# Performance work log

Hardware: AMD Instinct MI355X
Metric: run time of the kernel (lower is better)

## Reference

```python
"""One conditioned hybrid decoder layer: parallel stick-breaking attention and multi-head latent attention branches.

Inputs:
  x          (BATCH, SEQ, D_MODEL) float32 residual stream
  c          (BATCH, D_MODEL) float32 per-sequence conditioning vector
  positions  (BATCH, SEQ) int32 token positions (rotary phase of the MLA branch)
  per-layer parameters stacked on a leading DEPTH axis, final norm gain (D_MODEL,)
Output:
  (BATCH, SEQ, D_MODEL) final-RMSNormed residual stream.

Per layer: h = adaLN(RMSNorm(x), c); one combined input projection of h is split into
stick-breaking q/k/v + SiLU gate, MLA q-latent / kv-latent / shared rotary key + SiLU gate,
and two per-channel sigmoid merge gates. Each branch output is SiLU-gated, projected to
D_MODEL, the two branches are merged by their sigmoid gates, passed through one output
projection and added to the residual through the adaLN gate.
"""
import math
import jax, jax.numpy as jnp
from jax import lax
import numpy as np

D_MODEL = 1024
BATCH = 4
SEQ = 4096
DEPTH = 1

SB_HEADS = 8
SB_HEAD_DIM = 64
SB_WIDTH = SB_HEADS * SB_HEAD_DIM
MLA_HEADS = 8
MLA_NOPE_DIM = 64
MLA_ROPE_DIM = 32
MLA_V_DIM = 64
MLA_Q_RANK = 384
MLA_KV_RANK = 256
MLA_WIDTH = MLA_HEADS * MLA_V_DIM
MLA_QK_DIM = MLA_NOPE_DIM + MLA_ROPE_DIM

Q_BLOCK = 128
ROPE_BASE = 10000.0
EPS = 1e-6

SPLITS = (SB_WIDTH, SB_WIDTH, SB_WIDTH, SB_WIDTH,
          MLA_Q_RANK, MLA_KV_RANK, MLA_ROPE_DIM, MLA_WIDTH,
          D_MODEL, D_MODEL)
IN_WIDTH = int(sum(SPLITS))
SPLIT_POINTS = tuple(int(v) for v in np.cumsum(SPLITS)[:-1])


def rmsnorm(x, g):
    xf = x.astype(jnp.float32)
    y = xf * lax.rsqrt(jnp.mean(xf * xf, axis=-1, keepdims=True) + EPS)
    return (y * g.astype(jnp.float32)).astype(x.dtype)


def rope(x, positions):
    r = x.shape[-1]
    inv_freq = ROPE_BASE ** (-jnp.arange(0, r, 2, dtype=jnp.float32) / r)
    ang = positions.astype(jnp.float32)[:, :, None, None] * inv_freq
    cos, sin = jnp.cos(ang), jnp.sin(ang)
    xf = x.astype(jnp.float32)
    x1, x2 = xf[..., : r // 2], xf[..., r // 2:]
    return jnp.concatenate([x1 * cos - x2 * sin, x1 * sin + x2 * cos], axis=-1)


def to_blocks(t):
    b, h, s, d = t.shape
    return t.reshape(b, h, s // Q_BLOCK, Q_BLOCK, d).transpose(2, 0, 1, 3, 4)


def from_blocks(t):
    n, b, h, q, d = t.shape
    return t.transpose(1, 2, 0, 3, 4).reshape(b, h, n * q, d)


def stick_breaking_attention(q, k, v):
    s_len = k.shape[2]
    scale = 1.0 / math.sqrt(q.shape[-1])
    key_idx = jnp.arange(s_len)

    def block(args):
        qb, i = args
        z = jnp.einsum('bhqd,bhkd->bhqk', qb, k) * scale
        q_idx = i * Q_BLOCK + jnp.arange(Q_BLOCK)
        strict = key_idx[None, :] < q_idx[:, None]
        log_one_minus = jnp.where(strict, jax.nn.log_sigmoid(-z), 0.0)
        suffix = lax.cumsum(log_one_minus, axis=3, reverse=True) - log_one_minus
        w = jnp.where(strict, jnp.exp(jax.nn.log_sigmoid(z) + suffix), 0.0)
        return jnp.einsum('bhqk,bhkd->bhqd', w, v)

    n_blk = s_len // Q_BLOCK
    out = lax.map(block, (to_blocks(q), jnp.arange(n_blk)))
    return from_blocks(out)


def latent_attention(q_nope, q_pe, k_nope, k_pe, v):
    s_len = k_nope.shape[2]
    scale = 1.0 / math.sqrt(MLA_QK_DIM)
    key_idx = jnp.arange(s_len)

    def block(args):
        qn, qp, i = args
        sc = (jnp.einsum('bhqd,bhkd->bhqk', qn, k_nope)
              + jnp.einsum('bhqr,bkr->bhqk', qp, k_pe)) * scale
        q_idx = i * Q_BLOCK + jnp.arange(Q_BLOCK)
        causal = key_idx[None, :] <= q_idx[:, None]
        p = jax.nn.softmax(jnp.where(causal, sc, -jnp.inf), axis=-1)
        return jnp.einsum('bhqk,bhkd->bhqd', p, v)

    n_blk = s_len // Q_BLOCK
    out = lax.map(block, (to_blocks(q_nope), to_blocks(q_pe), jnp.arange(n_blk)))
    return from_blocks(out)


def split_heads(t, h):
    b, s, w = t.shape
    return t.reshape(b, s, h, w // h).transpose(0, 2, 1, 3)


def merge_heads(t):
    b, h, s, d = t.shape
    return t.transpose(0, 2, 1, 3).reshape(b, s, h * d)


def setup_inputs(seed: int = 0) -> dict:
    key = jax.random.key(seed)
    ks = jax.random.split(key, 16)
    f32 = jnp.float32

    def nrm(k, shape, fan_in, mult=1.0):
        return jax.random.normal(k, shape, f32) * (mult * fan_in ** -0.5)

    x = jax.random.normal(ks[0], (BATCH, SEQ, D_MODEL), f32)
    c = jax.random.normal(ks[1], (BATCH, D_MODEL), f32)
    positions = jnp.broadcast_to(jnp.arange(SEQ, dtype=jnp.int32), (BATCH, SEQ))
    w_ada = nrm(ks[2], (DEPTH, D_MODEL, 3 * D_MODEL), D_MODEL, 0.2)
    b_ada = jax.random.normal(ks[3], (DEPTH, 3 * D_MODEL), f32) * 0.02
    norm_gain = 1.0 + 0.02 * jax.random.normal(ks[4], (DEPTH, D_MODEL), f32)
    w_in = nrm(ks[5], (DEPTH, D_MODEL, IN_WIDTH), D_MODEL)
    q_norm_gain = 1.0 + 0.02 * jax.random.normal(ks[6], (DEPTH, MLA_Q_RANK), f32)
    w_uq = nrm(ks[7], (DEPTH, MLA_Q_RANK, MLA_HEADS * MLA_QK_DIM), MLA_Q_RANK)
    kv_norm_gain = 1.0 + 0.02 * jax.random.normal(ks[8], (DEPTH, MLA_KV_RANK), f32)
    w_ukv = nrm(ks[9], (DEPTH, MLA_KV_RANK, MLA_HEADS * (MLA_NOPE_DIM + MLA_V_DIM)), MLA_KV_RANK)
    w_branch_a = nrm(ks[10], (DEPTH, SB_WIDTH, D_MODEL), SB_WIDTH)
    w_branch_b = nrm(ks[11], (DEPTH, MLA_WIDTH, D_MODEL), MLA_WIDTH)
    w_out = nrm(ks[12], (DEPTH, D_MODEL, D_MODEL), D_MODEL)
    final_norm_gain = 1.0 + 0.02 * jax.random.normal(ks[13], (D_MODEL,), f32)
    return {"x": x, "c": c, "positions": positions, "w_ada": w_ada, "b_ada": b_ada,
            "norm_gain": norm_gain, "w_in": w_in, "q_norm_gain": q_norm_gain, "w_uq": w_uq,
            "kv_norm_gain": kv_norm_gain, "w_ukv": w_ukv, "w_branch_a": w_branch_a,
            "w_branch_b": w_branch_b, "w_out": w_out, "final_norm_gain": final_norm_gain}


def reference(x, c, positions, w_ada, b_ada, norm_gain, w_in, q_norm_gain, w_uq,
              kv_norm_gain, w_ukv, w_branch_a, w_branch_b, w_out, final_norm_gain):
    b, s, _ = x.shape
    f32 = jnp.float32
    for l in range(DEPTH):
        mod = c @ w_ada[l] + b_ada[l]
        shift, scale, gate = jnp.split(mod, 3, axis=-1)
        h = rmsnorm(x, norm_gain[l]) * (1.0 + scale[:, None, :]) + shift[:, None, :]

        proj = h @ w_in[l]
        (sb_q, sb_k, sb_v, sb_z, c_q, c_kv, k_rot, mla_z, g_a, g_b) = jnp.split(proj, SPLIT_POINTS, axis=-1)

        o_a = stick_breaking_attention(split_heads(sb_q, SB_HEADS).astype(f32),
                                       split_heads(sb_k, SB_HEADS).astype(f32),
                                       split_heads(sb_v, SB_HEADS).astype(f32))
        o_a = merge_heads(o_a).astype(x.dtype)
        y_a = (o_a * jax.nn.silu(sb_z)) @ w_branch_a[l]

        q = (rmsnorm(c_q, q_norm_gain[l]) @ w_uq[l]).reshape(b, s, MLA_HEADS, MLA_QK_DIM)
        q_nope = q[..., :MLA_NOPE_DIM].astype(f32)
        q_pe = rope(q[..., MLA_NOPE_DIM:], positions)
        kv = (rmsnorm(c_kv, kv_norm_gain[l]) @ w_ukv[l]).reshape(b, s, MLA_HEADS, MLA_NOPE_DIM + MLA_V_DIM)
        k_nope = kv[..., :MLA_NOPE_DIM].astype(f32)
        v_b = kv[..., MLA_NOPE_DIM:].astype(f32)
        k_pe = rope(k_rot[:, :, None, :], positions)[:, :, 0, :]
        o_b = latent_attention(q_nope.transpose(0, 2, 1, 3), q_pe.transpose(0, 2, 1, 3),
                               k_nope.transpose(0, 2, 1, 3), k_pe, v_b.transpose(0, 2, 1, 3))
        o_b = merge_heads(o_b).astype(x.dtype)
        y_b = (o_b * jax.nn.silu(mla_z)) @ w_branch_b[l]

        merged = jax.nn.sigmoid(g_a) * y_a + jax.nn.sigmoid(g_b) * y_b
        x = x + gate[:, None, :] * (merged @ w_out[l])
    return rmsnorm(x, final_norm_gain)
```

## Files before the change

kernel.hip:

```cpp
#include <hip/hip_runtime.h>
#include <hip/hip_cooperative_groups.h>
#include <stdint.h>
#include <stdio.h>
namespace cg = cooperative_groups;
#ifndef PROBE_DUP
#define PROBE_DUP 0
#endif

#define DI __device__ __forceinline__
typedef unsigned short bf16_t;
typedef __attribute__((ext_vector_type(8))) short bf16x8;
typedef __attribute__((ext_vector_type(4))) short s16x4;
typedef __attribute__((ext_vector_type(16))) float f32x16;
typedef __attribute__((ext_vector_type(2))) float f32x2;
typedef __attribute__((ext_vector_type(2))) __bf16 bf16x2v;
typedef __attribute__((ext_vector_type(4))) unsigned u32x4;
typedef __attribute__((ext_vector_type(2))) unsigned u32x2;
typedef __attribute__((ext_vector_type(4))) float f32x4;
#define MFMA(a, b, c) __builtin_amdgcn_mfma_f32_32x32x16_bf16((a), (b), (c), 0, 0, 0)

constexpr int NTOK = 16384, SEQL = 4096, DM = 1024;
constexpr int INW = 5280, INWP = 5376;
constexpr int NTHREADS = 512;
constexpr float LOG2E = 1.4426950408889634f;
constexpr float QS_SCALE = 0.125f * 1.4426950408889634f;
constexpr float QM_SCALE = 1.4426950408889634f / 9.797958971132712f;
constexpr float EPSN = 1e-6f;

constexpr int XCD_BAR_WORDS_C = 3456;
constexpr size_t al256(size_t v) { return (v + 255) & ~(size_t)255; }
constexpr size_t OFF_counter = 0;
constexpr size_t OFF_bar = OFF_counter + al256(256);
constexpr size_t OFF_MOD = OFF_bar + al256(XCD_BAR_WORDS_C * 4);
constexpr size_t OFF_ROPE = OFF_MOD + al256(4 * 3072 * 4 * 4);
constexpr size_t OFF_SSQ = OFF_ROPE + al256((size_t)NTOK * 32 * 4);
constexpr size_t OFF_Hb = OFF_SSQ + al256((size_t)2 * NTOK * 4);
constexpr size_t OFF_Qmla = OFF_Hb + al256((size_t)NTOK * 1024 * 2);
constexpr size_t OFF_WuqT = OFF_Qmla + al256((size_t)NTOK * 768 * 2);
constexpr size_t OFF_WukvT = OFF_WuqT + al256((size_t)768 * 384 * 2);
constexpr size_t OFF_WaT = OFF_WukvT + al256((size_t)1024 * 256 * 2);
constexpr size_t OFF_WbT = OFF_WaT + al256((size_t)1024 * 512 * 2);
constexpr size_t OFF_WoT = OFF_WbT + al256((size_t)1024 * 512 * 2);
constexpr size_t OFF_Qsb = OFF_WoT + al256((size_t)1024 * 1024 * 2);
constexpr size_t OFF_Ksb = OFF_Qsb + al256((size_t)NTOK * 512 * 2);
constexpr size_t OFF_VTsb = OFF_Ksb + al256((size_t)NTOK * 512 * 2);
constexpr size_t OFF_Zsb = OFF_VTsb + al256((size_t)NTOK * 512 * 2);
constexpr size_t OFF_OAg = OFF_Zsb + al256((size_t)NTOK * 512 * 2);
constexpr size_t OFF_OBg = OFF_OAg + al256((size_t)NTOK * 512 * 2);
constexpr size_t OFF_Zmla = OFF_OBg + al256((size_t)NTOK * 512 * 2);
constexpr size_t OFF_KPE = OFF_Zmla + al256((size_t)NTOK * 512 * 2);
constexpr size_t OFF_Knope = OFF_KPE + al256((size_t)NTOK * 32 * 2);
constexpr size_t OFF_VTmla = OFF_Knope + al256((size_t)NTOK * 512 * 2);
constexpr size_t WS_NEED = OFF_VTmla + al256((size_t)NTOK * 512 * 2);
struct Params {
  const float *x, *c; const int* pos;
  const float *w_ada, *b_ada, *norm_gain, *w_in, *q_gain, *w_uq, *kv_gain, *w_ukv, *w_a, *w_b, *w_out, *fgain;
  float* out;
  char* ws;
  DI int* counter() const { return (int*)(ws + OFF_counter); }
  DI unsigned* bar() const { return (unsigned*)(ws + OFF_bar); }
  DI float* MOD() const { return (float*)(ws + OFF_MOD); }
  DI float* ROPE() const { return (float*)(ws + OFF_ROPE); }
  DI float* SSQ() const { return (float*)(ws + OFF_SSQ); }
  DI bf16_t* Hb() const { return (bf16_t*)(ws + OFF_Hb); }
  DI bf16_t* Qmla() const { return (bf16_t*)(ws + OFF_Qmla); }
  DI bf16_t* WuqT() const { return (bf16_t*)(ws + OFF_WuqT); }
  DI bf16_t* WukvT() const { return (bf16_t*)(ws + OFF_WukvT); }
  DI bf16_t* WaT() const { return (bf16_t*)(ws + OFF_WaT); }
  DI bf16_t* WbT() const { return (bf16_t*)(ws + OFF_WbT); }
  DI bf16_t* WoT() const { return (bf16_t*)(ws + OFF_WoT); }
  DI bf16_t* Qsb() const { return (bf16_t*)(ws + OFF_Qsb); }
  DI bf16_t* Ksb() const { return (bf16_t*)(ws + OFF_Ksb); }
  DI bf16_t* VTsb() const { return (bf16_t*)(ws + OFF_VTsb); }
  DI bf16_t* Zsb() const { return (bf16_t*)(ws + OFF_Zsb); }
  DI bf16_t* OAg() const { return (bf16_t*)(ws + OFF_OAg); }
  DI bf16_t* OBg() const { return (bf16_t*)(ws + OFF_OBg); }
  DI bf16_t* Zmla() const { return (bf16_t*)(ws + OFF_Zmla); }
  DI bf16_t* KPE() const { return (bf16_t*)(ws + OFF_KPE); }
  DI bf16_t* Knope() const { return (bf16_t*)(ws + OFF_Knope); }
  DI bf16_t* VTmla() const { return (bf16_t*)(ws + OFF_VTmla); }
  DI bf16_t* MERGED() const { return Hb(); }
  DI bf16_t* WinT() const { return Qmla(); }
  DI bf16_t* CQ() const { return OAg(); }
  DI bf16_t* CKV() const { return OBg(); }
  DI bf16_t* GA() const { return (bf16_t*)out; }
  DI bf16_t* GB() const { return (bf16_t*)out + (size_t)NTOK * 1024; }
};


__device__ const float c_invfreq[16] = {
  1.0f, 0.5623413251903491f, 0.31622776601683794f, 0.1778279410038923f, 0.1f, 0.05623413251903491f, 0.03162277660168379f,
  0.01778279410038923f, 0.01f, 0.005623413251903491f, 0.0031622776601683794f, 0.001778279410038923f, 0.001f,
  0.0005623413251903491f, 0.00031622776601683794f, 0.0001778279410038923f};

DI unsigned pk2(float a, float b) { f32x2 v = {a, b}; bf16x2v r = __builtin_convertvector(v, bf16x2v); return __builtin_bit_cast(unsigned, r); }
DI bf16_t tobf(float a) { return (bf16_t)(pk2(a, 0.f) & 0xffffu); }
DI float bf2f(unsigned short u) { return __uint_as_float(((unsigned)u) << 16); }
DI bf16x8 pack8(float a0, float a1, float a2, float a3, float a4, float a5, float a6, float a7) {
  u32x4 p; p[0] = pk2(a0, a1); p[1] = pk2(a2, a3); p[2] = pk2(a4, a5); p[3] = pk2(a6, a7);
  return __builtin_bit_cast(bf16x8, p);
}
DI int crow(int reg, int h) { return (reg & 3) + 8 * (reg >> 2) + 4 * h; }
DI int opaque_tid() { int t = threadIdx.x; asm volatile("" : "+v"(t)); return t; }
DI float half_max(float v) {
  unsigned u = __float_as_uint(v);
  auto r = __builtin_amdgcn_permlane32_swap(u, u, false, false);
  return fmaxf(__uint_as_float(r[0]), __uint_as_float(r[1]));
}
DI float half_sum(float v) {
  unsigned u = __float_as_uint(v);
  auto r = __builtin_amdgcn_permlane32_swap(u, u, false, false);
  return __uint_as_float(r[0]) + __uint_as_float(r[1]);
}
DI float sigmoidf_fast(float v) { return __builtin_amdgcn_rcpf(1.f + __builtin_amdgcn_exp2f(-v * LOG2E)); }
DI float siluf_fast(float v) { return v * sigmoidf_fast(v); }

#define XB_TMO      128
#define XB_XCNT(j)  (256  + 64 * (j))
#define XB_XSUB(j)  (1280 + 64 * (j))
#define XB_XGEN(j)  (2304 + 64 * (j))
#define XB_TOP      3328
#define XB_TOPGEN   3392
#define XCD_BAR_WORDS 3456
#define XB_SPIN_CAP (1u << 18)
#define LAS __attribute__((address_space(3)))
DI unsigned xb_ld(unsigned* p)              { return __hip_atomic_load(p, __ATOMIC_RELAXED, __HIP_MEMORY_SCOPE_AGENT); }
DI unsigned xb_add(unsigned* p, unsigned v) { return __hip_atomic_fetch_add(p, v, __ATOMIC_RELAXED, __HIP_MEMORY_SCOPE_AGENT); }
DI unsigned xb_xcc_id() { return (unsigned)__builtin_amdgcn_s_getreg((3 << 11) | 20) & 0xFu; }
#define XB_SPIN(cond, bar) do { unsigned _sp = 0; while (cond) { __builtin_amdgcn_s_sleep(1); \
    if ((++_sp & 255u) == 0u) { if (xb_ld(&(bar)[XB_TMO])) break; if (_sp > XB_SPIN_CAP) { atomicAdd(&(bar)[XB_TMO], 1u); break; } } } } while (0)
struct XcdBarrier { unsigned* bar; unsigned x; volatile LAS unsigned* st; };
DI XcdBarrier xcd_barrier_post(unsigned* bar, volatile LAS unsigned* st) {
  XcdBarrier b; b.bar = bar; b.x = xb_xcc_id(); b.st = st;
  if (threadIdx.x == 0) (void)xb_add(&bar[XB_XCNT(b.x)], 1u);
  return b;
}
DI void xcd_barrier_complete(unsigned* bar, unsigned x, unsigned& nloc, unsigned& nx) {
  const unsigned G = gridDim.x * gridDim.y * gridDim.z;
  unsigned sum, cnt, mine, sp = 0u;
  for (;;) {
    sum = 0u; cnt = 0u; mine = 0u;
#pragma unroll
    for (unsigned j = 0; j < 16; ++j) { const unsigned c = xb_ld(&bar[XB_XCNT(j)]); sum += c; cnt += (c > 0u) ? 1u : 0u; mine = (j == x) ? c : mine; }
    if (sum == G) break;
    __builtin_amdgcn_s_sleep(1);
    if ((++sp & 255u) == 0u) { if (xb_ld(&bar[XB_TMO])) break; if (sp > XB_SPIN_CAP) { atomicAdd(&bar[XB_TMO], 1u); break; } }
  }
  nloc = mine > 0u ? mine : 1u; nx = cnt > 0u ? cnt : 1u;
}
DI void xcd_barrier(unsigned* bar_, volatile LAS unsigned* st_) {
  XcdBarrier b; b.bar = bar_; b.st = st_; b.x = 0;
  asm volatile("s_waitcnt vmcnt(0)" ::: "memory");
  __syncthreads();
  if (threadIdx.x == 0) {
    unsigned* bar = b.bar;
    b.x = xb_xcc_id();
    __builtin_amdgcn_s_waitcnt(0);
    unsigned nloc = b.st[0], nx = b.st[1];
    if (nloc == 0u) { xcd_barrier_complete(bar, b.x, nloc, nx); b.st[0] = nloc; b.st[1] = nx; }
    const unsigned old = xb_add(&bar[XB_XSUB(b.x)], 1u);
    const unsigned gen = old / nloc;
    if (old + 1u == (gen + 1u) * nloc) {
      __builtin_amdgcn_fence(__ATOMIC_RELEASE, "agent");
      asm volatile("s_waitcnt vmcnt(0)" ::: "memory");
      const unsigned og = xb_add(&bar[XB_TOP], 1u);
      const unsigned tg = og / nx;
      if (og + 1u == (tg + 1u) * nx) xb_add(&bar[XB_TOPGEN], 1u);
      else XB_SPIN(xb_ld(&bar[XB_TOPGEN]) == tg, bar);
      __builtin_amdgcn_fence(__ATOMIC_ACQUIRE, "agent");
      xb_add(&bar[XB_XGEN(b.x)], 1u);
      asm volatile("s_waitcnt vmcnt(0)" ::: "memory");
    } else {
      XB_SPIN(xb_ld(&bar[XB_XGEN(b.x)]) == gen, bar);
      __builtin_amdgcn_fence(__ATOMIC_ACQUIRE, "agent");
      asm volatile("s_waitcnt vmcnt(0)" ::: "memory");
    }
  }
  __syncthreads();
}

constexpr int GSTR = 72;
constexpr int GBUF = 128 * GSTR;
constexpr int SMEM_BYTES = 131072 + 4096;

constexpr int G8_HT = 128 * 64;
DI int lds_byte(int r, int c) { const int st = (r >> 4) * 2 + (c >> 5), rr = r & 15, cc = c & 31, ob = rr * 64 + cc * 2; return st * 1024 + (ob ^ (((ob >> 9) & 1) << 5)); }
DI void stage_rc(int b, int& R, int& C) { const int st = b / 1024, sb = b % 1024, swz = sb ^ (((sb >> 9) & 1) << 5); R = (st >> 1) * 16 + swz / 64; C = (st & 1) * 32 + (swz % 64) / 2; }

DI void gemm8_tile(const bf16_t* __restrict__ A, const bf16_t* __restrict__ Bt, const int K, bf16_t* shm, f32x4 (&acc)[2][2][4][2]) {
  const int tid = opaque_tid();
  const int wid = tid >> 6, lane = tid & 63, wr = wid >> 2, wc = wid & 3, fr = lane & 15, fq = lane >> 4;
  const int swz = (fr * 64 + fq * 16) ^ ((fr >> 3) << 5);
  const char* aRd = (const char*)shm + swz + wr * 8192;
  const char* bRd = (const char*)shm + 65536 + swz + wc * 4096;
  int sr0, sc0, sr1, sc1;
  stage_rc(tid * 16, sr0, sc0);
  stage_rc(tid * 16 + 8192, sr1, sc1);
  const unsigned so0 = (unsigned)(sr0 * K + sc0) * 2u, so1 = (unsigned)(sr1 * K + sc1) * 2u;
  char* const stw = (char*)shm + __builtin_amdgcn_readfirstlane(tid & ~63) * 16;
  const char* const Ab = (const char*)A;
  const char* const Bb = (const char*)Bt;
#define SA(b, h) (((b) * 2 + (h)) * 16384)
#define SB(b, h) ((4 + (b) * 2 + (h)) * 16384)
#define STAGE(P, BASE, br, kt) do { const char* g_ = (BASE) + ((long)(br) * K + (long)(kt) * 64) * 2;                        \
    __builtin_amdgcn_global_load_lds((const unsigned*)(g_ + so0), (unsigned*)(stw + (P)), 16, 0, 0);                          \
    __builtin_amdgcn_global_load_lds((const unsigned*)(g_ + so1), (unsigned*)(stw + (P) + 8192), 16, 0, 0); } while (0)
#define LDA(dst, b, h) _Pragma("unroll") for (int m = 0; m < 4; ++m) _Pragma("unroll") for (int k = 0; k < 2; ++k) \
    dst[m][k] = *reinterpret_cast<const bf16x8*>(aRd + ((b) * 2 + (h)) * 16384 + (m * 2 + k) * 1024)
#define LDB(dst, b, h) _Pragma("unroll") for (int n = 0; n < 2; ++n) _Pragma("unroll") for (int k = 0; k < 2; ++k) \
    dst[n][k] = *reinterpret_cast<const bf16x8*>(bRd + ((b) * 2 + (h)) * 16384 + (n * 2 + k) * 1024)
#define MMA(ai, bj, At_, Bt_) do { __builtin_amdgcn_s_setprio(1);                                                          \
    _Pragma("unroll") for (int m = 0; m < 4; ++m) _Pragma("unroll") for (int n = 0; n < 2; ++n) _Pragma("unroll") for (int k = 0; k < 2; ++k) \
      acc[ai][bj][m][n] = __builtin_amdgcn_mfma_f32_16x16x32_bf16(At_[m][k], Bt_[n][k], acc[ai][bj][m][n], 0, 0, 0);       \
    __builtin_amdgcn_s_setprio(0); } while (0)
#define WAIT_V(n) asm volatile("s_waitcnt vmcnt(" #n ")" ::: "memory")
#define WAIT_L(n) asm volatile("s_waitcnt lgkmcnt(" #n ")" ::: "memory")
#define BAR __builtin_amdgcn_s_barrier()
#define SCHED __builtin_amdgcn_sched_barrier(0)
  bf16x8 At[4][2], B0[2][2], B1[2][2];
  const int nt = K / 64;
  WAIT_V(0);
  STAGE(SB(0, 0), Bb, 0, 0); STAGE(SA(0, 0), Ab, 0, 0);
  STAGE(SB(0, 1), Bb, 128, 0); STAGE(SA(0, 1), Ab, 128, 0);
  if (wr == 1) BAR;
  WAIT_V(4); BAR;
  STAGE(SB(1, 0), Bb, 0, 1); STAGE(SA(1, 0), Ab, 0, 1); STAGE(SB(1, 1), Bb, 128, 1);
  WAIT_V(6); BAR;
  for (int t = 0; t < nt - 2; t += 2) {
    LDB(B0, 0, 0); SCHED; LDA(At, 0, 0); STAGE(SA(1, 1), Ab, 128, t + 1);
    WAIT_L(8); BAR; WAIT_L(0); MMA(0, 0, At, B0); BAR; SCHED;
    LDB(B1, 0, 1); STAGE(SB(0, 0), Bb, 0, t + 2);
    BAR; WAIT_L(0); MMA(0, 1, At, B1); BAR;
    LDA(At, 0, 1); STAGE(SA(0, 0), Ab, 0, t + 2);
    BAR; WAIT_L(0); MMA(1, 0, At, B0); BAR; SCHED;
    STAGE(SB(0, 1), Bb, 128, t + 2);
// ... 144 lines not shown
        a0 += wv[kk] * p.c[kb + kk]; a1 += wv[kk] * p.c[1024 + kb + kk]; a2 += wv[kk] * p.c[2048 + kb + kk]; a3 += wv[kk] * p.c[3072 + kb + kk];
      }
      float* red = (float*)smem + half * 1024;
      red[(kgp * 4 + 0) * 32 + col] = a0; red[(kgp * 4 + 1) * 32 + col] = a1; red[(kgp * 4 + 2) * 32 + col] = a2; red[(kgp * 4 + 3) * 32 + col] = a3;
      __syncthreads();
      if (tid < 128) {
        const int b = tid >> 5, cc = tid & 31;
        float s = (kq == 0) ? p.b_ada[n0 + cc] : 0.f;
#pragma unroll
        for (int g = 0; g < 8; ++g) s += red[(g * 4 + b) * 32 + cc];
        p.MOD()[(size_t)(b * 3072 + n0 + cc) * 4 + kq] = s;
      }
      __syncthreads();
      continue;
    }
    v -= U_MOD;
    if (v < U_WIN) { wconv_unit(p.w_in, INW, 1024, p.WinT(), nullptr, v >> 4, v & 15, 1, tile, tid); continue; }
    v -= U_WIN;
    if (v < U_WUQ) { wconv_unit(p.w_uq, 768, 384, p.WuqT(), p.q_gain, v / 6, v % 6, 0, tile, tid); continue; }
    v -= U_WUQ;
    if (v < U_WUKV) { wconv_unit(p.w_ukv, 1024, 256, p.WukvT(), p.kv_gain, v >> 2, v & 3, 0, tile, tid); continue; }
    v -= U_WUKV;
    if (v < U_WA) { wconv_unit(p.w_a, 1024, 512, p.WaT(), nullptr, v >> 3, v & 7, 0, tile, tid); continue; }
    v -= U_WA;
    if (v < U_WB) { wconv_unit(p.w_b, 1024, 512, p.WbT(), nullptr, v >> 3, v & 7, 0, tile, tid); continue; }
    v -= U_WB;
    if (v < U_WO) { wconv_unit(p.w_out, 1024, 1024, p.WoT(), nullptr, v >> 4, v & 15, 0, tile, tid); continue; }
    v -= U_WO;
    {
      const int idx = v * 256 + tid, tok = idx >> 4, i = idx & 15;
      const float ang = (float)p.pos[tok] * c_invfreq[i];
      double t = (double)ang * 0.15915494309189535;
      t -= rint(t);
      const float tf = (float)t;
      p.ROPE()[(size_t)tok * 32 + i] = __builtin_amdgcn_cosf(tf);
      p.ROPE()[(size_t)tok * 32 + 16 + i] = __builtin_amdgcn_sinf(tf);
    }
  }
}

DI float mod_get(const float* MOD, int b, int n) { const float4 q = *(const float4*)(MOD + (size_t)(b * 3072 + n) * 4); return (q.x + q.y) + (q.z + q.w); }

DI void phase_h(const Params& p, char* smem) {
  const int tid = opaque_tid(), lane = tid & 63, w = tid >> 6;
  float* gs = (float*)smem;
  float* sh = gs + 1024;
  const int xq = blockIdx.x & 7, lb = blockIdx.x >> 3, nlb = gridDim.x >> 3;
  const bool xmap = (gridDim.x & 7) == 0;
  for (int rgi = xmap ? lb : (int)blockIdx.x; rgi < (xmap ? 32 : NTOK / 64); rgi += (xmap ? nlb : (int)gridDim.x)) {
    const int rg = xmap ? (32 * xq + rgi) : rgi;
    const int b = (rg * 64) >> 12;
    __syncthreads();
#pragma unroll
    for (int i = 0; i < 2; ++i) {
      const int k = tid + 512 * i;
      gs[k] = p.norm_gain[k] * (1.f + mod_get(p.MOD(), b, 1024 + k));
      sh[k] = mod_get(p.MOD(), b, k);
    }
    __syncthreads();
#pragma unroll 2
    for (int rr = 0; rr < 8; ++rr) {
      const int row = rg * 64 + w * 8 + rr;
      const float* xr = p.x + (size_t)row * DM;
      float4 v[4];
      float ss = 0.f;
#pragma unroll
      for (int i = 0; i < 2; ++i) {
        const int e = 8 * (lane + 64 * i);
        v[2 * i] = *(const float4*)(xr + e);
        v[2 * i + 1] = *(const float4*)(xr + e + 4);
        ss += v[2 * i].x * v[2 * i].x + v[2 * i].y * v[2 * i].y + v[2 * i].z * v[2 * i].z + v[2 * i].w * v[2 * i].w;
        ss += v[2 * i + 1].x * v[2 * i + 1].x + v[2 * i + 1].y * v[2 * i + 1].y + v[2 * i + 1].z * v[2 * i + 1].z + v[2 * i + 1].w * v[2 * i + 1].w;
      }
#pragma unroll
      for (int o = 32; o >= 1; o >>= 1) ss += __shfl_xor(ss, o);
      const float rn = __builtin_amdgcn_rsqf(ss * (1.f / DM) + EPSN);
#pragma unroll
      for (int i = 0; i < 2; ++i) {
        const int e = 8 * (lane + 64 * i);
        const float4 g0 = *(const float4*)(gs + e), g1 = *(const float4*)(gs + e + 4);
        const float4 s0 = *(const float4*)(sh + e), s1 = *(const float4*)(sh + e + 4);
        *(bf16x8*)(p.Hb() + (size_t)row * DM + e) =
            pack8(v[2 * i].x * rn * g0.x + s0.x, v[2 * i].y * rn * g0.y + s0.y, v[2 * i].z * rn * g0.z + s0.z, v[2 * i].w * rn * g0.w + s0.w,
                  v[2 * i + 1].x * rn * g1.x + s1.x, v[2 * i + 1].y * rn * g1.y + s1.y, v[2 * i + 1].z * rn * g1.z + s1.z, v[2 * i + 1].w * rn * g1.w + s1.w);
      }
    }
  }
  __syncthreads();
}

DI void g1_epi(const Params& p, const float* sC, const int m0, const int n0, const int ct, const bool do_ssq) {
    if (ct < 4) {
      epi_rows(sC, [&](int, int row, int cc, const float (&v)[8]) {
        float o[8];
#pragma unroll
        for (int j = 0; j < 8; ++j) o[j] = v[j] * QS_SCALE;
        store8(p.Qsb() + (size_t)(m0 + row) * 512 + n0 + cc, o); });
    } else if (ct < 8) {
      epi_rows(sC, [&](int, int row, int cc, const float (&v)[8]) { store8(p.Ksb() + (size_t)(m0 + row) * 512 + n0 - 512 + cc, v); });
    } else if (ct < 12) {
      epi_vt(sC, p.VTsb(), m0, (n0 - 1024) >> 6, 0, 7);
    } else if (ct < 16) {
      epi_rows(sC, [&](int, int row, int cc, const float (&v)[8]) {
        float o[8];
#pragma unroll
        for (int j = 0; j < 8; ++j) o[j] = siluf_fast(v[j]);
        store8(p.Zsb() + (size_t)(m0 + row) * 512 + n0 - 1536 + cc, o); });
    } else if (ct < 19) {
      epi_rows(sC, [&](int, int row, int cc, const float (&v)[8]) {
        store8(p.CQ() + (size_t)(m0 + row) * 384 + n0 - 2048 + cc, v);
        float q = 0.f;
#pragma unroll
        for (int j = 0; j < 8; ++j) q += v[j] * v[j];
        q += __shfl_xor(q, 1); q += __shfl_xor(q, 2); q += __shfl_xor(q, 4); q += __shfl_xor(q, 8);
        if (do_ssq && (threadIdx.x & 15) == 0) atomicAdd(p.SSQ() + m0 + row, q); });
    } else if (ct < 21) {
      epi_rows(sC, [&](int, int row, int cc, const float (&v)[8]) {
        store8(p.CKV() + (size_t)(m0 + row) * 256 + n0 - 2432 + cc, v);
        float q = 0.f;
#pragma unroll
        for (int j = 0; j < 8; ++j) q += v[j] * v[j];
        q += __shfl_xor(q, 1); q += __shfl_xor(q, 2); q += __shfl_xor(q, 4); q += __shfl_xor(q, 8);
        if (do_ssq && (threadIdx.x & 15) == 0) atomicAdd(p.SSQ() + NTOK + m0 + row, q); });
    } else if (ct < 25) {
      epi_rows(sC, [&](int, int row, int cc, const float (&v)[8]) {
        float o[8];
#pragma unroll
        for (int j = 0; j < 8; ++j) o[j] = siluf_fast(v[j]);
        store8(p.Zmla() + (size_t)(m0 + row) * 512 + n0 - 2688 + cc, o); });
    } else if (ct < 33) {
      epi_rows(sC, [&](int, int row, int cc, const float (&v)[8]) {
        float o[8];
#pragma unroll
        for (int j = 0; j < 8; ++j) o[j] = sigmoidf_fast(v[j]);
        store8(p.GA() + (size_t)(m0 + row) * 1024 + n0 - 3200 + cc, o); });
    } else if (ct < 41) {
      epi_rows(sC, [&](int, int row, int cc, const float (&v)[8]) {
        float o[8];
#pragma unroll
        for (int j = 0; j < 8; ++j) o[j] = sigmoidf_fast(v[j]);
        store8(p.GB() + (size_t)(m0 + row) * 1024 + n0 - 4224 + cc, o); });
    } else {
      epi_rows(sC, [&](int, int row, int cc, const float (&v)[8]) {
        if (cc < 32) {
          float o[8];
#pragma unroll
          for (int j = 0; j < 8; ++j) o[j] = v[j];
          rope8(sC, p.ROPE(), m0 + row, row, cc, o);
          store8(p.KPE() + (size_t)(m0 + row) * 32 + cc, o);
        } });
    }
}

DI void phase_g1(const Params& p, char* smem, bool do_ssq = true) {
  bf16_t* shm = (bf16_t*)smem;
  float* sC = (float*)smem;
  constexpr int NCT = INWP / 256;
  const int xq = blockIdx.x & 7, lb = blockIdx.x >> 3, nlb = gridDim.x >> 3;
  const bool xmap = (gridDim.x & 7) == 0;
  for (int t = xmap ? lb : (int)blockIdx.x; t < (xmap ? 8 * NCT : 64 * NCT); t += (xmap ? nlb : (int)gridDim.x)) {
    int rt, ct2;
    if (xmap) { ct2 = t >> 3; rt = 8 * xq + (t & 7); } else { rt = t / NCT; ct2 = t % NCT; }
    const int m0 = rt * 256, n0 = ct2 * 256;
    f32x4 acc[2][2][4][2];
    zero_acc8(acc);
    gemm8_tile(p.Hb() + (size_t)m0 * DM, p.WinT() + (size_t)n0 * DM, DM, shm, acc);
#pragma unroll
    for (int ai = 0; ai < 2; ++ai)
#pragma unroll
      for (int bj = 0; bj < 2; ++bj) {
        __syncthreads();
        accq_to_lds(acc[ai][bj], sC);
        __syncthreads();
        g1_epi(p, sC, m0 + ai * 128, n0 + bj * 128, ct2 * 2 + bj, do_ssq);
      }
    __syncthreads();
  }
}

DI void g2_epi_q(const Params& p, const float* sC, const float* rsq, const int m0, const int n0) {
  epi_rows(sC, [&](int, int row, int cc, const float (&v)[8]) {
    const int col = n0 + cc;
    float o[8];
#pragma unroll
    for (int j = 0; j < 8; ++j) o[j] = v[j];
    if (((col >> 5) % 3) == 2) rope8(sC, p.ROPE(), m0 + row, row, cc, o);
    const float sc = rsq[row] * QM_SCALE;
#pragma unroll
    for (int j = 0; j < 8; ++j) o[j] *= sc;
    store8(p.Qmla() + (size_t)(m0 + row) * 768 + col, o);
  });
}
DI void g2_epi_kv(const Params& p, const float* sC, const float* rsq, const int m0, const int head) {
  epi_rows(sC, [&](int, int row, int cc, const float (&v)[8]) {
    if (cc < 64) {
      const float sc = rsq[row];
      float o[8];
#pragma unroll
      for (int j = 0; j < 8; ++j) o[j] = v[j] * sc;
      store8(p.Knope() + (size_t)(m0 + row) * 512 + head * 64 + cc, o);
    } });
  const int b = m0 >> 12, s0 = m0 & 4095;
  for (int c = opaque_tid(); c < 1024; c += 512) {
    const int col = c & 63, rc = c >> 6;
    float v[8];
#pragma unroll
    for (int j = 0; j < 8; ++j) v[j] = sC[(rc * 8 + j) * CSTR + 64 + col] * rsq[rc * 8 + j];
    store8(p.VTmla() + ((size_t)((b * 8 + head) * 64 + col)) * SEQL + s0 + rc * 8, v);
  }
}

DI void phase_g2(const Params& p, char* smem) {
  bf16_t* shm = (bf16_t*)smem;
  float* sC = (float*)smem;
  float* rs = (float*)(smem + 131072);
  const int xq = blockIdx.x & 7, lb = blockIdx.x >> 3, nlb = gridDim.x >> 3;
  const bool xmap = (gridDim.x & 7) == 0;
  for (int tt = xmap ? lb : (int)blockIdx.x; tt < (xmap ? 56 : 448); tt += (xmap ? nlb : (int)gridDim.x)) {
    bool isq; int rt, ct;
    if (xmap) { isq = tt < 24; const int v2 = isq ? tt : tt - 24; rt = 8 * xq + (v2 & 7); ct = v2 >> 3; }
    else { isq = tt < 192; const int v2 = isq ? tt : tt - 192; rt = isq ? v2 / 3 : v2 >> 2; ct = isq ? v2 % 3 : v2 & 3; }
    const int m0 = rt * 256, n0 = ct * 256;
    f32x4 acc[2][2][4][2];
    zero_acc8(acc);
    if (isq) {
      if (threadIdx.x < 256) rs[threadIdx.x] = __builtin_amdgcn_rsqf(p.SSQ()[m0 + threadIdx.x] * (1.f / 384.f) + EPSN);
      gemm8_tile(p.CQ() + (size_t)m0 * 384, p.WuqT() + (size_t)n0 * 384, 384, shm, acc);
#pragma unroll
      for (int ai = 0; ai < 2; ++ai)
#pragma unroll
        for (int bj = 0; bj < 2; ++bj) {
          __syncthreads();
          accq_to_lds(acc[ai][bj], sC);
          __syncthreads();
          g2_epi_q(p, sC, rs + ai * 128, m0 + ai * 128, n0 + bj * 128);
        }
    } else {
      if (threadIdx.x < 256) rs[threadIdx.x] = __builtin_amdgcn_rsqf(p.SSQ()[NTOK + m0 + threadIdx.x] * (1.f / 256.f) + EPSN);
      gemm8_tile(p.CKV() + (size_t)m0 * 256, p.WukvT() + (size_t)n0 * 256, 256, shm, acc);
#pragma unroll
      for (int ai = 0; ai < 2; ++ai)
#pragma unroll
        for (int bj = 0; bj < 2; ++bj) {
          __syncthreads();
          accq_to_lds(acc[ai][bj], sC);
          __syncthreads();
          g2_epi_kv(p, sC, rs + ai * 128, m0 + ai * 128, ct * 2 + bj);
        }
    }
    __syncthreads();
  }
}

constexpr int VSTR = 68;

template <bool MLA>
DI void attn_item(const Params& p, int b, int h, int qb, char* smem) {
  constexpr int DK = MLA ? 96 : 64;
  constexpr int KSTR = MLA ? 104 : 72;
  constexpr int NKS = DK / 16;
  bf16_t* sK = (bf16_t*)smem;
  bf16_t* sV = sK + 2 * 64 * KSTR;
  const int tid = threadIdx.x, lane = tid & 63, w = tid >> 6, r = lane & 31, hh = lane >> 5;
  const int tokb = b * SEQL;
  const int tok0 = tokb + qb * 256;
  const int qw = qb * 256 + w * 32;

  bf16x8 qf[NKS];
  {
    const bf16_t* qptr = MLA ? (p.Qmla() + (size_t)(tok0 + w * 32 + r) * 768 + h * 96 + hh * 8) : (p.Qsb() + (size_t)(tok0 + w * 32 + r) * 512 + h * 64 + hh * 8);
#pragma unroll
    for (int ks = 0; ks < NKS; ++ks) qf[ks] = *(const bf16x8*)(qptr + ks * 16);
  }
  bf16x8 tf[2];
  if (!MLA) {
#pragma unroll
    for (int st = 0; st < 2; ++st)
#pragma unroll
      for (int e = 0; e < 8; ++e) { const int j = 16 * st + 8 * (e >> 2) + 4 * hh + (e & 3); tf[st][e] = (j >= r) ? (short)0x3F80 : (short)0; }
  }

  f32x16 oacc[2];
#pragma unroll
  for (int i = 0; i < 16; ++i) { oacc[0][i] = 0.f; oacc[1][i] = 0.f; }
  float carry = 0.f;
  float mrun = 0.f, lrun = 0.f;

  const bf16_t* Kg = MLA ? p.Knope() : p.Ksb();
  const bf16_t* VTg = (MLA ? p.VTmla() : p.VTsb()) + (size_t)((b * 8 + h) * 64) * SEQL;
  const int nt = 4 * qb + 4;

  uint4 xk0, xv0, xp, yk0, yv0, yp;
  xp = make_uint4(0, 0, 0, 0); yp = xp;
  const int prow = tid >> 3, pch = tid & 7;
  const bf16_t* kgp = Kg + (size_t)(tokb + prow) * 512 + h * 64 + pch * 8;
  const bf16_t* vgp = VTg + (size_t)prow * SEQL + pch * 8;
  const bf16_t* pgp = p.KPE() + (size_t)(tokb + ((tid & 255) >> 2)) * 32 + (tid & 3) * 8;
#define ATT_GLOAD(P, kt_)                                                          \
  {                                                                                \
    const int kt__ = (kt_);                                                        \
    P##k0 = *(const uint4*)(kgp + (size_t)(kt__ * 64) * 512);                      \
    P##v0 = *(const uint4*)(vgp + kt__ * 64);                                      \
    if (MLA && tid < 256) P##p = *(const uint4*)(pgp + (size_t)(kt__ * 64) * 32);  \
  }
#define ATT_SWRITE(P, buf_)                                                        \
  {                                                                                \
    bf16_t* dK = sK + (buf_) * 64 * KSTR;                                          \
    bf16_t* dV = sV + (buf_) * 64 * VSTR;                                          \
    *(uint4*)(dK + prow * KSTR + pch * 8) = P##k0;                                 \
    uint2* dv0 = (uint2*)(dV + prow * VSTR + pch * 8);                             \
    dv0[0] = make_uint2(P##v0.x, P##v0.y); dv0[1] = make_uint2(P##v0.z, P##v0.w);  \
    if (MLA && tid < 256) *(uint4*)(dK + (tid >> 2) * KSTR + 64 + (tid & 3) * 8) = P##p; \
  }
#define ATT_KT(i_) (MLA ? (i_) : (nt - 1 - (i_)))

  ATT_GLOAD(x, ATT_KT(0));
  ATT_GLOAD(y, ATT_KT(1));
  ATT_SWRITE(x, 0);
  __syncthreads();
  bool alive = true;
  for (int it0 = 0; alive; it0 += 2) {
#pragma unroll
   for (int half = 0; half < 2; ++half) {
    const int it = it0 + half;
    const int kt = ATT_KT(it);
    const int cur = half;
    const bool more = (it + 1 < nt);
    if (it + 2 < nt) { if (half == 0) ATT_GLOAD(x, ATT_KT(it + 2)) else ATT_GLOAD(y, ATT_KT(it + 2)) }
    const bf16_t* cK = sK + cur * 64 * KSTR;
    const bf16_t* cV = sV + cur * 64 * VSTR;
    if (MLA) {
      if (kt * 64 <= qw + 31) {
        f32x16 s0, s1;
        {
          const float sinit = -mrun;
#pragma unroll
          for (int i = 0; i < 16; ++i) { s0[i] = sinit; s1[i] = sinit; }
        }
        __builtin_amdgcn_s_setprio(1);
#pragma unroll
        for (int ks = 0; ks < NKS; ++ks) {
          const bf16x8 k0 = *(const bf16x8*)(cK + r * KSTR + ks * 16 + hh * 8);
          const bf16x8 k1 = *(const bf16x8*)(cK + (32 + r) * KSTR + ks * 16 + hh * 8);
          s0 = MFMA(k0, qf[ks], s0);
          s1 = MFMA(k1, qf[ks], s1);
        }
        __builtin_amdgcn_s_setprio(0);
        if (kt * 64 + 63 > qw) {
          const int lim = qw + r - kt * 64;
#pragma unroll
          for (int i = 0; i < 16; ++i) { if (crow(i, hh) > lim) s0[i] = -1e30f; if (32 + crow(i, hh) > lim) s1[i] = -1e30f; }
        }
        float m0 = fmaxf(fmaxf(s0[0], s0[1]), s0[2]), m1 = fmaxf(fmaxf(s1[0], s1[1]), s1[2]);
#pragma unroll
        for (int i = 3; i < 15; i += 2) { m0 = fmaxf(fmaxf(m0, s0[i]), s0[i + 1]); m1 = fmaxf(fmaxf(m1, s1[i]), s1[i + 1]); }
        float mloc = fmaxf(fmaxf(m0, s0[15]), fmaxf(m1, s1[15]));
        mloc = half_max(mloc);
        const bool first = (it == 0);
        const float delta = first ? mloc : fmaxf(mloc, 0.f);
        if (first || __builtin_amdgcn_ballot_w64(delta > 0.f) != 0ull) {
          const float alpha = first ? 0.f : __builtin_amdgcn_exp2f(-delta);
          mrun += delta;
          lrun *= alpha;
#pragma unroll
          for (int i = 0; i < 16; ++i) { oacc[0][i] *= alpha; oacc[1][i] *= alpha; s0[i] -= delta; s1[i] -= delta; }
        }
        float ps0 = 0.f, ps1 = 0.f;
#pragma unroll
        for (int i = 0; i < 16; ++i) { s0[i] = __builtin_amdgcn_exp2f(s0[i]); s1[i] = __builtin_amdgcn_exp2f(s1[i]); ps0 += s0[i]; ps1 += s1[i]; }
        lrun += ps0 + ps1;
        bf16x8 pf4[4];
        pf4[0] = pack8(s0[0], s0[1], s0[2], s0[3], s0[4], s0[5], s0[6], s0[7]);
        pf4[1] = pack8(s0[8], s0[9], s0[10], s0[11], s0[12], s0[13], s0[14], s0[15]);
        pf4[2] = pack8(s1[0], s1[1], s1[2], s1[3], s1[4], s1[5], s1[6], s1[7]);
        pf4[3] = pack8(s1[8], s1[9], s1[10], s1[11], s1[12], s1[13], s1[14], s1[15]);
        __builtin_amdgcn_s_setprio(1);
#pragma unroll
        for (int st = 0; st < 4; ++st)
#pragma unroll
          for (int dt = 0; dt < 2; ++dt) {
            const bf16_t* vp = cV + (dt * 32 + r) * VSTR + st * 16 + 4 * hh;
            const s16x4 lo = *(const s16x4*)vp;
            const s16x4 hi = *(const s16x4*)(vp + 8);
            const bf16x8 vf = __builtin_shufflevector(lo, hi, 0, 1, 2, 3, 4, 5, 6, 7);
            oacc[dt] = MFMA(vf, pf4[st], oacc[dt]);
          }
        __builtin_amdgcn_s_setprio(0);
      }
    } else
#pragma unroll
    for (int si = 0; si < 2; ++si) {
      const int sub = MLA ? si : (1 - si);
      const int kb = kt * 64 + sub * 32;
      if (kb > qw) continue;
      const bool diag = (kb == qw);
      f32x16 s;
      {
        const float sinit = MLA ? -mrun : 0.f;
#pragma unroll
        for (int i = 0; i < 16; ++i) s[i] = sinit;
      }
      __builtin_amdgcn_s_setprio(1);
#pragma unroll
// ... 369 lines not shown
```

Baseline: 664.0 us.

## Move last input-projection column tile into the G2 phase to balance work

Phase G1 now covers only 20 of the 21 column tiles of the input projection. The last tile (column tile 20, which does not need the sum-of-squares output) is scheduled inside phase G2, where it runs alongside the q/kv up-projection tiles with a hand-balanced assignment when the grid holds 256 blocks. To let this tile run after G1 without being overwritten, WinT gets its own workspace region instead of aliasing Qmla. The aim is to cut tail imbalance at the phase barriers, at the cost of extra workspace memory and a hardcoded schedule for one grid size.

Result: no change. 656.8 us (-1.1%).

```diff
diff --git a/kernel.hip b/kernel.hip
--- a/kernel.hip
+++ b/kernel.hip
@@ -51,7 +51,8 @@
 constexpr size_t OFF_KPE = OFF_Zmla + al256((size_t)NTOK * 512 * 2);
 constexpr size_t OFF_Knope = OFF_KPE + al256((size_t)NTOK * 32 * 2);
 constexpr size_t OFF_VTmla = OFF_Knope + al256((size_t)NTOK * 512 * 2);
-constexpr size_t WS_NEED = OFF_VTmla + al256((size_t)NTOK * 512 * 2);
+constexpr size_t OFF_WinT = OFF_VTmla + al256((size_t)NTOK * 512 * 2);
+constexpr size_t WS_NEED = OFF_WinT + al256((size_t)INWP * 1024 * 2);
 struct Params {
   const float *x, *c; const int* pos;
   const float *w_ada, *b_ada, *norm_gain, *w_in, *q_gain, *w_uq, *kv_gain, *w_ukv, *w_a, *w_b, *w_out, *fgain;
@@ -80,7 +81,7 @@
   DI bf16_t* Knope() const { return (bf16_t*)(ws + OFF_Knope); }
   DI bf16_t* VTmla() const { return (bf16_t*)(ws + OFF_VTmla); }
   DI bf16_t* MERGED() const { return Hb(); }
-  DI bf16_t* WinT() const { return Qmla(); }
+  DI bf16_t* WinT() const { return (bf16_t*)(ws + OFF_WinT); }
   DI bf16_t* CQ() const { return OAg(); }
   DI bf16_t* CKV() const { return OBg(); }
   DI bf16_t* GA() const { return (bf16_t*)out; }
@@ -531,29 +532,33 @@
     }
 }
 
-DI void phase_g1(const Params& p, char* smem, bool do_ssq = true) {
+DI void g1_tile(const Params& p, char* smem, const int rt, const int ct2, const bool do_ssq) {
   bf16_t* shm = (bf16_t*)smem;
   float* sC = (float*)smem;
-  constexpr int NCT = INWP / 256;
+  const int m0 = rt * 256, n0 = ct2 * 256;
+  f32x4 acc[2][2][4][2];
+  zero_acc8(acc);
+  gemm8_tile(p.Hb() + (size_t)m0 * DM, p.WinT() + (size_t)n0 * DM, DM, shm, acc);
+#pragma unroll
+  for (int ai = 0; ai < 2; ++ai)
+#pragma unroll
+    for (int bj = 0; bj < 2; ++bj) {
+      __syncthreads();
+      accq_to_lds(acc[ai][bj], sC);
+      __syncthreads();
+      g1_epi(p, sC, m0 + ai * 128, n0 + bj * 128, ct2 * 2 + bj, do_ssq);
+    }
+  __syncthreads();
+}
+
+constexpr int G1_NCT = 20;
+DI void phase_g1(const Params& p, char* smem, bool do_ssq = true) {
   const int xq = blockIdx.x & 7, lb = blockIdx.x >> 3, nlb = gridDim.x >> 3;
   const bool xmap = (gridDim.x & 7) == 0;
-  for (int t = xmap ? lb : (int)blockIdx.x; t < (xmap ? 8 * NCT : 64 * NCT); t += (xmap ? nlb : (int)gridDim.x)) {
+  for (int t = xmap ? lb : (int)blockIdx.x; t < (xmap ? 8 * G1_NCT : 64 * G1_NCT); t += (xmap ? nlb : (int)gridDim.x)) {
     int rt, ct2;
-    if (xmap) { ct2 = t >> 3; rt = 8 * xq + (t & 7); } else { rt = t / NCT; ct2 = t % NCT; }
-    const int m0 = rt * 256, n0 = ct2 * 256;
-    f32x4 acc[2][2][4][2];
-    zero_acc8(acc);
-    gemm8_tile(p.Hb() + (size_t)m0 * DM, p.WinT() + (size_t)n0 * DM, DM, shm, acc);
-#pragma unroll
-    for (int ai = 0; ai < 2; ++ai)
-#pragma unroll
-      for (int bj = 0; bj < 2; ++bj) {
-        __syncthreads();
-        accq_to_lds(acc[ai][bj], sC);
-        __syncthreads();
-        g1_epi(p, sC, m0 + ai * 128, n0 + bj * 128, ct2 * 2 + bj, do_ssq);
-      }
-    __syncthreads();
+    if (xmap) { ct2 = t >> 3; rt = 8 * xq + (t & 7); } else { rt = t / G1_NCT; ct2 = t % G1_NCT; }
+    g1_tile(p, smem, rt, ct2, do_ssq);
   }
 }
 
@@ -589,45 +594,55 @@
   }
 }
 
-DI void phase_g2(const Params& p, char* smem) {
+DI void g2_tile(const Params& p, char* smem, const bool isq, const int rt, const int ct) {
   bf16_t* shm = (bf16_t*)smem;
   float* sC = (float*)smem;
   float* rs = (float*)(smem + 131072);
+  const int m0 = rt * 256, n0 = ct * 256;
+  f32x4 acc[2][2][4][2];
+  zero_acc8(acc);
+  if (isq) {
+    if (threadIdx.x < 256) rs[threadIdx.x] = __builtin_amdgcn_rsqf(p.SSQ()[m0 + threadIdx.x] * (1.f / 384.f) + EPSN);
+    gemm8_tile(p.CQ() + (size_t)m0 * 384, p.WuqT() + (size_t)n0 * 384, 384, shm, acc);
+#pragma unroll
+    for (int ai = 0; ai < 2; ++ai)
+#pragma unroll
+      for (int bj = 0; bj < 2; ++bj) {
+        __syncthreads();
+        accq_to_lds(acc[ai][bj], sC);
+        __syncthreads();
+        g2_epi_q(p, sC, rs + ai * 128, m0 + ai * 128, n0 + bj * 128);
+      }
+  } else {
+    if (threadIdx.x < 256) rs[threadIdx.x] = __builtin_amdgcn_rsqf(p.SSQ()[NTOK + m0 + threadIdx.x] * (1.f / 256.f) + EPSN);
+    gemm8_tile(p.CKV() + (size_t)m0 * 256, p.WukvT() + (size_t)n0 * 256, 256, shm, acc);
+#pragma unroll
+    for (int ai = 0; ai < 2; ++ai)
+#pragma unroll
+      for (int bj = 0; bj < 2; ++bj) {
+        __syncthreads();
+        accq_to_lds(acc[ai][bj], sC);
+        __syncthreads();
+        g2_epi_kv(p, sC, rs + ai * 128, m0 + ai * 128, ct * 2 + bj);
+      }
+  }
+  __syncthreads();
+}
+
+DI void phase_g2(const Params& p, char* smem) {
   const int xq = blockIdx.x & 7, lb = blockIdx.x >> 3, nlb = gridDim.x >> 3;
-  const bool xmap = (gridDim.x & 7) == 0;
-  for (int tt = xmap ? lb : (int)blockIdx.x; tt < (xmap ? 56 : 448); tt += (xmap ? nlb : (int)gridDim.x)) {
-    bool isq; int rt, ct;
-    if (xmap) { isq = tt < 24; const int v2 = isq ? tt : tt - 24; rt = 8 * xq + (v2 & 7); ct = v2 >> 3; }
-    else { isq = tt < 192; const int v2 = isq ? tt : tt - 192; rt = isq ? v2 / 3 : v2 >> 2; ct = isq ? v2 % 3 : v2 & 3; }
-    const int m0 = rt * 256, n0 = ct * 256;
-    f32x4 acc[2][2][4][2];
-    zero_acc8(acc);
-    if (isq) {
-      if (threadIdx.x < 256) rs[threadIdx.x] = __builtin_amdgcn_rsqf(p.SSQ()[m0 + threadIdx.x] * (1.f / 384.f) + EPSN);
-      gemm8_tile(p.CQ() + (size_t)m0 * 384, p.WuqT() + (size_t)n0 * 384, 384, shm, acc);
-#pragma unroll
-      for (int ai = 0; ai < 2; ++ai)
-#pragma unroll
-        for (int bj = 0; bj < 2; ++bj) {
-          __syncthreads();
-          accq_to_lds(acc[ai][bj], sC);
-          __syncthreads();
-          g2_epi_q(p, sC, rs + ai * 128, m0 + ai * 128, n0 + bj * 128);
-        }
-    } else {
-      if (threadIdx.x < 256) rs[threadIdx.x] = __builtin_amdgcn_rsqf(p.SSQ()[NTOK + m0 + threadIdx.x] * (1.f / 256.f) + EPSN);
-      gemm8_tile(p.CKV() + (size_t)m0 * 256, p.WukvT() + (size_t)n0 * 256, 256, shm, acc);
-#pragma unroll
-      for (int ai = 0; ai < 2; ++ai)
-#pragma unroll
-        for (int bj = 0; bj < 2; ++bj) {
-          __syncthreads();
-          accq_to_lds(acc[ai][bj], sC);
-          __syncthreads();
-          g2_epi_kv(p, sC, rs + ai * 128, m0 + ai * 128, ct * 2 + bj);
-        }
-    }
-    __syncthreads();
+  if ((gridDim.x & 7) == 0 && nlb == 32) {
+    if (lb < 8) { g1_tile(p, smem, 8 * xq + lb, G1_NCT, false); return; }
+    const int v = lb - 8;
+    g2_tile(p, smem, true, 8 * xq + (v & 7), v >> 3);
+    g2_tile(p, smem, false, 8 * xq + (v & 7), v >> 3);
+    if (lb < 16) { const int v2 = 24 + v; g2_tile(p, smem, false, 8 * xq + (v2 & 7), v2 >> 3); }
+  } else {
+    for (int tt = blockIdx.x; tt < 64 + 192 + 256; tt += gridDim.x) {
+      if (tt < 64) g1_tile(p, smem, tt, G1_NCT, false);
+      else if (tt < 256) { const int v = tt - 64; g2_tile(p, smem, true, v / 3, v % 3); }
+      else { const int v = tt - 256; g2_tile(p, smem, false, v >> 2, v & 3); }
+    }
   }
 }
 
```
